# Kernel optimization log

Measured on AMD Instinct MI355X. Metric: run time of the kernel, lower is better.

The kernel has to match this reference:

```python
import math
import jax, jax.numpy as jnp
from jax import lax

D_MODEL = 1024
BATCH = 4
SEQ = 8192
DEPTH = 2

GRID_W = 64
CTX_LEN = 256
N_BRANCH = 4
BRANCH_WIDTH = 256
POOL_WIDTH = 256
POOL_GROUPS = 4
POOL_GROUP_DIM = POOL_WIDTH // POOL_GROUPS
POOL_WINDOWS = (2, 4, 8, 16)
NA_HEADS = 4
NA_HEAD_DIM = 64
NA_WIDTH = NA_HEADS * NA_HEAD_DIM
NA_ROWS = 8
NA_COLS = 16
DIFF_HEADS = 4
DIFF_HEAD_DIM = 32
DIFF_QK_WIDTH = DIFF_HEADS * 2 * DIFF_HEAD_DIM
DIFF_V_WIDTH = DIFF_HEADS * 2 * DIFF_HEAD_DIM
MLA_HEADS = 4
MLA_NOPE_DIM = 64
MLA_ROPE_DIM = 32
MLA_V_DIM = 64
MLA_Q_RANK = 256
MLA_KV_RANK = 128
FFN_HIDDEN = 2816
N_ADA = 9
ROPE_BASE = 10000.0
Q_BLOCK = 128
NORM_EPS = 1e-6
NEG_INF = -1e30
MIX_SPLITS = (POOL_WIDTH, NA_WIDTH, NA_WIDTH, NA_WIDTH, DIFF_QK_WIDTH, DIFF_QK_WIDTH, DIFF_V_WIDTH, MLA_Q_RANK, MLA_KV_RANK, MLA_ROPE_DIM, N_BRANCH * D_MODEL)
MIX_IN_WIDTH = sum(MIX_SPLITS)


def rmsnorm(x, g):
    xf = x.astype(jnp.float32)
    y = xf * lax.rsqrt(jnp.mean(xf * xf, axis=-1, keepdims=True) + NORM_EPS)
    return (y * g.astype(jnp.float32)).astype(x.dtype)


def modulate(xn, shift, scale):
    return xn * (1 + scale) + shift


def swiglu(x, w_in, w_out):
    a, b = jnp.split(x @ w_in, 2, axis=-1)
    return (jax.nn.silu(a) * b) @ w_out


def split_heads(t, h):
    b, n, _ = t.shape
    return t.reshape(b, n, h, -1).transpose(0, 2, 1, 3)


def merge_heads(t):
    b, h, n, d = t.shape
    return t.transpose(0, 2, 1, 3).reshape(b, n, h * d)


def split_mix(proj):
    points, acc = [], 0
    for w in MIX_SPLITS[:-1]:
        acc += w
        points.append(acc)
    return jnp.split(proj, points, axis=-1)


def rope_tables(n, rot_dim):
    t = jnp.arange(n, dtype=jnp.int32)
    pos = jnp.stack([t // GRID_W, t % GRID_W], axis=0).astype(jnp.float32)
    half = rot_dim // 2
    inv = ROPE_BASE ** (-jnp.arange(0, half, 2, dtype=jnp.float32) / half)
    ang = pos[:, :, None] * inv
    return jnp.cos(ang), jnp.sin(ang)


def apply_axial_rope(x, cos, sin):
    half = x.shape[-1] // 2
    quarter = half // 2
    outs = []
    for a in range(2):
        xa = x[..., a * half:(a + 1) * half].astype(jnp.float32)
        x1, x2 = xa[..., :quarter], xa[..., quarter:]
        outs.append(x1 * cos[a] - x2 * sin[a])
        outs.append(x1 * sin[a] + x2 * cos[a])
    return jnp.concatenate(outs, axis=-1).astype(x.dtype)


def sweep_query_blocks(fn, q, axis):
    n = q.shape[axis]
    nb = n // Q_BLOCK
    qb = q.reshape(q.shape[:axis] + (nb, Q_BLOCK) + q.shape[axis + 1:])
    qb = jnp.moveaxis(qb, axis, 0)
    out = lax.map(fn, qb)
    out = jnp.moveaxis(out, 0, 2)
    return out.reshape(out.shape[:2] + (n, out.shape[-1]))


def softmax_attend(q, k, v, scale):
    s = jnp.einsum('bhqd,bhkd->bhqk', q, k).astype(jnp.float32) * scale
    p = jax.nn.softmax(s, axis=-1).astype(v.dtype)
    return jnp.einsum('bhqk,bhkd->bhqd', p, v)


def centred_mean_minus_self(u, w):
    n = u.shape[1]
    cs = jnp.cumsum(u.astype(jnp.float32), axis=1)
    cs = jnp.pad(cs, ((0, 0), (1, 0), (0, 0)))
    i = jnp.arange(n)
    lo = jnp.clip(i - w // 2, 0, n)
    hi = jnp.clip(i - w // 2 + w, 0, n)
    cnt = (hi - lo).astype(jnp.float32)
    mean = (cs[:, hi] - cs[:, lo]) / cnt[None, :, None]
    return mean.astype(u.dtype) - u


def pool_mixer(u, w_grp, scale):
    b, n, _ = u.shape
    ug = u.reshape(b, n, POOL_GROUPS, POOL_GROUP_DIM)
    pooled = jnp.stack([centred_mean_minus_self(ug[:, :, g], w) for g, w in enumerate(POOL_WINDOWS)], axis=2)
    y = jnp.einsum('bngc,gce->bnge', pooled, w_grp).reshape(b, n, POOL_WIDTH)
    return y * scale


def neighbourhood_attention(q, k, v, kc, vc, rpb):
    b, h, n, dh = q.shape
    rows = n // GRID_W
    kr = min(NA_ROWS, rows)
    scale = dh ** -0.5
    r = jnp.arange(rows)
    key_rows = jnp.clip(r - kr // 2, 0, rows - kr)[:, None] + jnp.arange(kr)[None, :]
    j = jnp.arange(GRID_W)
    col_start = jnp.clip(j - NA_COLS // 2, 0, GRID_W - NA_COLS)
    col_ok = (j[None, :] >= col_start[:, None]) & (j[None, :] < col_start[:, None] + NA_COLS)
    dr = key_rows - r[:, None]
    dc = jnp.clip(j[None, :] - j[:, None] + NA_COLS - 1, 0, 2 * NA_COLS - 2)
    bias = jnp.take(rpb[:, dr + NA_ROWS - 1], dc, axis=-1).astype(jnp.float32)
    bias = jnp.where(col_ok, bias, NEG_INF).transpose(0, 1, 3, 2, 4)
    qg = q.reshape(b, h, rows, GRID_W, dh)
    kg = k.reshape(b, h, rows, GRID_W, dh)[:, :, key_rows]
    vg = v.reshape(b, h, rows, GRID_W, dh)[:, :, key_rows]
    s_loc = jnp.einsum('bhrqd,bhrikd->bhrqik', qg, kg).astype(jnp.float32) * scale + bias[None]
    s_ctx = jnp.einsum('bhrqd,bhld->bhrql', qg, kc).astype(jnp.float32) * scale
    n_loc = kr * GRID_W
    s = jnp.concatenate([s_loc.reshape(b, h, rows, GRID_W, n_loc), s_ctx], axis=-1)
    p = jax.nn.softmax(s, axis=-1).astype(v.dtype)
    p_loc = p[..., :n_loc].reshape(b, h, rows, GRID_W, kr, GRID_W)
    out = jnp.einsum('bhrqik,bhrikd->bhrqd', p_loc, vg) + jnp.einsum('bhrql,bhld->bhrqd', p[..., n_loc:], vc)
    return out.reshape(b, h, n, dh)


def diff_heads(t):
    b, n, _ = t.shape
    return t.reshape(b, n, DIFF_HEADS, 2, DIFF_HEAD_DIM).transpose(0, 2, 3, 1, 4)


def diff_attend(q, k, v, lam):
    s = jnp.einsum('bhcqd,bhckd->bhcqk', q, k).astype(jnp.float32) * DIFF_HEAD_DIM ** -0.5
    p = jax.nn.softmax(s, axis=-1)
    w = (p[:, :, 0] - lam * p[:, :, 1]).astype(v.dtype)
    return jnp.einsum('bhqk,bhke->bhqe', w, v)


def mla_project(qa, kva, kr, lp, rope):
    q = split_heads(rmsnorm(qa, lp['mla_q_norm_g']) @ lp['mla_w_qb'], MLA_HEADS)
    kv = split_heads(rmsnorm(kva, lp['mla_kv_norm_g']) @ lp['mla_w_kvb'], MLA_HEADS)
    q_nope, q_rope = q[..., :MLA_NOPE_DIM], q[..., MLA_NOPE_DIM:]
    k_nope, v = kv[..., :MLA_NOPE_DIM], kv[..., MLA_NOPE_DIM:]
    kr = kr[:, None]
    if rope is not None:
        q_rope = apply_axial_rope(q_rope, *rope)
        kr = apply_axial_rope(kr, *rope)
    q = jnp.concatenate([q_nope, q_rope], axis=-1)
    k = jnp.concatenate([k_nope, jnp.broadcast_to(kr, k_nope.shape[:-1] + (MLA_ROPE_DIM,))], axis=-1)
    return q, k, v


def merge_branches(ys, gate, w_branch, w_out):
    b, n, _ = gate.shape
    g = jax.nn.sigmoid(gate).reshape(b, n, N_BRANCH, D_MODEL)
    merged = g[:, :, 0] * (ys[0] @ w_branch[0])
    for i in range(1, N_BRANCH):
        merged = merged + g[:, :, i] * (ys[i] @ w_branch[i])
    return merged @ w_out


def token_mixing(u, uc, lp, lam_init, rope_diff, rope_mla, ctx_out):
    (a_pool, a_nq, a_nk, a_nv, a_dq, a_dk, a_dv, a_mq, a_mkv, a_mkr, a_gate) = split_mix(u @ lp['mix_w_in'])
    (c_pool, c_nq, c_nk, c_nv, c_dq, c_dk, c_dv, c_mq, c_mkv, c_mkr, c_gate) = split_mix(uc @ lp['mix_w_in'])
    y_pool = pool_mixer(a_pool, lp['pool_w'], lp['pool_scale'])
    nk_c, nv_c = split_heads(c_nk, NA_HEADS), split_heads(c_nv, NA_HEADS)
    y_na = merge_heads(neighbourhood_attention(split_heads(a_nq, NA_HEADS), split_heads(a_nk, NA_HEADS), split_heads(a_nv, NA_HEADS), nk_c, nv_c, lp['na_rpb']))
    dl = lp['diff_lambda'].astype(jnp.float32)
    lam = jnp.exp(jnp.sum(dl[0] * dl[1])) - jnp.exp(jnp.sum(dl[2] * dl[3])) + lam_init
    dq = apply_axial_rope(diff_heads(a_dq), *rope_diff)
    dk = apply_axial_rope(diff_heads(a_dk), *rope_diff)
    dv = split_heads(a_dv, DIFF_HEADS)
    dq_c, dk_c, dv_c = diff_heads(c_dq), diff_heads(c_dk), split_heads(c_dv, DIFF_HEADS)
    dk_all = jnp.concatenate([dk, dk_c], axis=3)
    dv_all = jnp.concatenate([dv, dv_c], axis=2)
    d_out = sweep_query_blocks(lambda qb: diff_attend(qb, dk_all, dv_all, lam), dq, axis=3)
    def diff_post(o):
        return merge_heads(rmsnorm(o, lp['diff_subln_g']) * (1.0 - lam_init))
    y_diff = diff_post(d_out)
    mla_scale = (MLA_NOPE_DIM + MLA_ROPE_DIM) ** -0.5
    mq, mk, mv = mla_project(a_mq, a_mkv, a_mkr, lp, rope_mla)
    mq_c, mk_c, mv_c = mla_project(c_mq, c_mkv, c_mkr, lp, None)
    mk_all = jnp.concatenate([mk, mk_c], axis=2)
    mv_all = jnp.concatenate([mv, mv_c], axis=2)
    y_mla = merge_heads(sweep_query_blocks(lambda qb: softmax_attend(qb, mk_all, mv_all, mla_scale), mq, axis=2))
    y = merge_branches([y_pool, y_na, y_diff, y_mla], a_gate, lp['branch_w_out'], lp['mix_w_out'])
    if not ctx_out:
        return y, None
    yc_pool = pool_mixer(c_pool, lp['pool_w'], lp['pool_scale'])
    yc_na = merge_heads(softmax_attend(split_heads(c_nq, NA_HEADS), nk_c, nv_c, NA_HEAD_DIM ** -0.5))
    yc_diff = diff_post(diff_attend(dq_c, dk_c, dv_c, lam))
    yc_mla = merge_heads(softmax_attend(mq_c, mk_c, mv_c, mla_scale))
    yc = merge_branches([yc_pool, yc_na, yc_diff, yc_mla], c_gate, lp['branch_w_out'], lp['mix_w_out'])
    return y, yc


def trunk_layer(h, hc, ada_lat, ada_ctx, lp, lam_init, rope_diff, rope_mla, ctx_out):
    m = jnp.split(ada_lat[:, None, :], N_ADA, axis=-1)
    mc = jnp.split(ada_ctx[None, :], N_ADA, axis=-1)

    def ffn_update(t, mod, sub, ffn_idx):
        tn = modulate(rmsnorm(t, lp['norm_g'][sub]), mod[3 * sub], mod[3 * sub + 1])
        return t + 0.5 * mod[3 * sub + 2] * swiglu(tn, lp['ffn_w_in'][ffn_idx], lp['ffn_w_out'][ffn_idx])

    h = ffn_update(h, m, 0, 0)
    hc = ffn_update(hc, mc, 0, 0)
    u = modulate(rmsnorm(h, lp['norm_g'][1]), m[3], m[4])
    uc = modulate(rmsnorm(hc, lp['norm_g'][1]), mc[3], mc[4])
    y, yc = token_mixing(u, uc, lp, lam_init, rope_diff, rope_mla, ctx_out)
    h = h + m[5] * y
    h = ffn_update(h, m, 2, 1)
    if ctx_out:
        hc = hc + mc[5] * yc
        hc = ffn_update(hc, mc, 2, 1)
    return h, hc


def setup_inputs(seed: int = 0) -> dict:
    key = jax.random.key(seed)
# ... rest of the reference not shown
```

## Files before the change

kernel.hip:

```cpp
#include <hip/hip_runtime.h>
#include <hip/hip_cooperative_groups.h>
#include <cstdio>
namespace cg = cooperative_groups;

#define LAS __attribute__((address_space(3)))
typedef unsigned short bf16_t;
typedef short bf16x8 __attribute__((ext_vector_type(8)));
typedef short s16x4 __attribute__((ext_vector_type(4)));
typedef float f32x4 __attribute__((ext_vector_type(4)));
typedef float f32x16 __attribute__((ext_vector_type(16)));
typedef unsigned u32x4 __attribute__((ext_vector_type(4)));
typedef unsigned u32x2 __attribute__((ext_vector_type(2)));

#ifndef PROBE_MASK
#define PROBE_MASK 0
#endif
#ifndef N_LAUNCH_MODE
#define N_LAUNCH_MODE 1
#endif

constexpr int RL = 32768, RA = 33792, FH = 2816;
constexpr int PJW = 2304;
constexpr int C_NQ = 256, C_NK = 512, C_NV = 768, C_DQ = 1024, C_DK = 1280, C_DV = 1536, C_MQ = 1792, C_MKV = 2048, C_MKR = 2176;
constexpr float LOG2E = 1.4426950408889634f;
constexpr float NEPS = 1e-6f;
constexpr int XCD_BAR_WORDS_C = 3456;

constexpr size_t SZ_W1 = 2ull * 5632 * 1024 * 2, SZ_W2 = 2ull * 1024 * 2816 * 2, SZ_WM = 6400ull * 1024 * 2, SZ_WL = 1024ull * 384 * 2, SZ_WB = 4ull * 1024 * 256 * 2, SZ_WO = 1024ull * 1024 * 2;
constexpr size_t OFF_W1 = 0, OFF_W2 = OFF_W1 + SZ_W1, OFF_WM = OFF_W2 + SZ_W2, OFF_WL = OFF_WM + SZ_WM, OFF_WB = OFF_WL + SZ_WL, OFF_WO = OFF_WB + SZ_WB;
constexpr size_t OFF_HC = OFF_WO + SZ_WO;
constexpr size_t OFF_MOD = OFF_HC + 1024ull * 1024 * 4;
constexpr size_t OFF_ROPE = OFF_MOD + 2ull * 5 * 9216 * 4;
constexpr size_t OFF_RSTD = OFF_ROPE + 128 * 8 * 8;
constexpr size_t OFF_A = OFF_RSTD + (size_t)RA * 2 * 4;
constexpr size_t OFF_B = OFF_A + (size_t)RA * 1024 * 2;
constexpr size_t OFF_C = OFF_B + (size_t)RA * PJW * 2;
constexpr size_t OFF_D = OFF_C + (size_t)RA * 4096;
constexpr size_t OFF_MK = OFF_D + (size_t)RA * 384 * 2, OFF_MV = OFF_MK + (size_t)RA * 384 * 2;
constexpr size_t OFF_BAR = OFF_D + (size_t)RA * 1024 * 2;
constexpr size_t WS_END = OFF_BAR + XCD_BAR_WORDS_C * 4;

struct Params {
    const float *x, *c, *ctx, *c_ctx, *ada_w, *ada_b, *norm_g, *ffn_w_in, *ffn_w_out, *mix_w_in, *pool_w, *pool_scale, *na_rpb, *diff_lambda, *diff_subln_g,
        *mla_q_norm_g, *mla_kv_norm_g, *mla_w_qb, *mla_w_kvb, *branch_w_out, *mix_w_out, *final_norm_g;
    float* out; unsigned char* ws;
    int ph_lo, ph_hi;
};

typedef const __attribute__((address_space(4))) Params* PK;

__device__ __forceinline__ unsigned cvt_pk_bf16(float lo, float hi) { unsigned r; asm volatile("v_cvt_pk_bf16_f32 %0, %1, %2" : "=v"(r) : "v"(lo), "v"(hi)); return r; }
__device__ __forceinline__ float bf_lo(unsigned u) { return __uint_as_float(u << 16); }
__device__ __forceinline__ float bf_hi(unsigned u) { return __uint_as_float(u & 0xffff0000u); }
__device__ __forceinline__ float fast_exp2(float x) { return __builtin_amdgcn_exp2f(x); }
__device__ __forceinline__ float fast_rcp(float x) { return __builtin_amdgcn_rcpf(x); }
__device__ __forceinline__ float sigmoidf_(float x) { return fast_rcp(1.0f + fast_exp2(-x * LOG2E)); }
__device__ __forceinline__ float shflx(float v, int m) {
    int lane = __builtin_amdgcn_mbcnt_hi(~0u, __builtin_amdgcn_mbcnt_lo(~0u, 0)); asm volatile("" : "+v"(lane));
    return __int_as_float(__builtin_amdgcn_ds_bpermute((lane ^ m) << 2, __float_as_int(v)));
}
__device__ __forceinline__ float wave_sum(float v) {
    v += shflx(v, 32); v += shflx(v, 16); v += shflx(v, 8); v += shflx(v, 4); v += shflx(v, 2); v += shflx(v, 1); return v;
}
__device__ __forceinline__ int opaque_tid() { int t = threadIdx.x; asm volatile("" : "+v"(t)); return t; }
__device__ __forceinline__ int opaque_bid() { int t = blockIdx.x; asm volatile("" : "+s"(t)); return t; }
__device__ __forceinline__ int opaque_gdim() { int t = gridDim.x; asm volatile("" : "+s"(t)); return t; }
__device__ __forceinline__ int clampi(int v, int lo, int hi) { return v < lo ? lo : (v > hi ? hi : v); }

#define XB_TMO      128
#define XB_XCNT(j)  (256  + 64 * (j))
#define XB_XSUB(j)  (1280 + 64 * (j))
#define XB_XGEN(j)  (2304 + 64 * (j))
#define XB_TOP      3328
#define XB_TOPGEN   3392
#define XCD_BAR_WORDS 3456
#define XB_SPIN_CAP (1u << 20)
__device__ __forceinline__ unsigned xb_ld(unsigned* p)              { return __hip_atomic_load(p, __ATOMIC_RELAXED, __HIP_MEMORY_SCOPE_AGENT); }
__device__ __forceinline__ unsigned xb_add(unsigned* p, unsigned v) { return __hip_atomic_fetch_add(p, v, __ATOMIC_RELAXED, __HIP_MEMORY_SCOPE_AGENT); }
__device__ __forceinline__ unsigned xb_xcc_id() { return (unsigned)__builtin_amdgcn_s_getreg((3 << 11) | 20) & 0xFu; }
#define XB_SPIN(cond, bar) do { unsigned _sp = 0; while (cond) { __builtin_amdgcn_s_sleep(1); \
    if ((++_sp & 255u) == 0u) { if (xb_ld(&(bar)[XB_TMO])) break; if (_sp > XB_SPIN_CAP) { atomicAdd(&(bar)[XB_TMO], 1u); break; } } } } while (0)
__device__ __forceinline__ void xcd_barrier_post(unsigned* bar) { if (opaque_tid() == 0) (void)xb_add(&bar[XB_XCNT(xb_xcc_id())], 1u); }
__device__ __forceinline__ void xcd_barrier_complete(unsigned* bar, unsigned x, unsigned& nloc, unsigned& nx) {
    const unsigned G = gridDim.x;
    unsigned sum, cnt, mine, sp = 0u;
    for (;;) {
        sum = 0u; cnt = 0u; mine = 0u;
#pragma unroll
        for (unsigned j = 0; j < 16; ++j) { const unsigned c = xb_ld(&bar[XB_XCNT(j)]); sum += c; cnt += (c > 0u) ? 1u : 0u; mine = (j == x) ? c : mine; }
        if (sum == G) break;
        __builtin_amdgcn_s_sleep(1);
        if ((++sp & 255u) == 0u) { if (xb_ld(&bar[XB_TMO])) break; if (sp > XB_SPIN_CAP) { atomicAdd(&bar[XB_TMO], 1u); break; } }
    }
    nloc = mine > 0u ? mine : 1u; nx = cnt > 0u ? cnt : 1u;
}
__device__ __forceinline__ void xcd_barrier(unsigned* bar, volatile LAS unsigned* st) {
    asm volatile("s_waitcnt vmcnt(0)" ::: "memory");
    __syncthreads();
    if (opaque_tid() == 0) {
        const unsigned x = xb_xcc_id();
        __builtin_amdgcn_s_waitcnt(0);
        unsigned nloc = st[0], nx = st[1];
        if (nloc == 0u) { xcd_barrier_complete(bar, x, nloc, nx); st[0] = nloc; st[1] = nx; }
        const unsigned old = xb_add(&bar[XB_XSUB(x)], 1u);
        const unsigned gen = old / nloc;
        if (old + 1u == (gen + 1u) * nloc) {
            __builtin_amdgcn_fence(__ATOMIC_RELEASE, "agent");
            asm volatile("s_waitcnt vmcnt(0)" ::: "memory");
            const unsigned og = xb_add(&bar[XB_TOP], 1u);
            const unsigned tg = og / nx;
            if (og + 1u == (tg + 1u) * nx) xb_add(&bar[XB_TOPGEN], 1u);
            else XB_SPIN(xb_ld(&bar[XB_TOPGEN]) == tg, bar);
            __builtin_amdgcn_fence(__ATOMIC_ACQUIRE, "agent");
            xb_add(&bar[XB_XGEN(x)], 1u);
            asm volatile("s_waitcnt vmcnt(0)" ::: "memory");
        } else {
            XB_SPIN(xb_ld(&bar[XB_XGEN(x)]) == gen, bar);
            __builtin_amdgcn_fence(__ATOMIC_ACQUIRE, "agent");
            asm volatile("s_waitcnt vmcnt(0)" ::: "memory");
        }
    }
    __syncthreads();
}

namespace pg8 {
constexpr int BM = 256, BK = 64, HALF = 128, HTB = HALF * BK * 2, STAGE_BYTES = 8 * HTB, NXCD = 8, WGM = 8;
__device__ __forceinline__ int lds_byte(int r, int c) { const int st = (r >> 4) * 2 + (c >> 5), rr = r & 15, cc = c & 31, ob = rr * 64 + cc * 2; return st * 1024 + (ob ^ (((ob >> 9) & 1) << 5)); }
__device__ __forceinline__ void stage_rc(int b, int& R, int& C) { const int st = b / 1024, sb = b % 1024, swz = sb ^ (((sb >> 9) & 1) << 5); R = (st >> 1) * 16 + swz / 64; C = (st & 1) * 32 + (swz % 64) / 2; }
__device__ __forceinline__ int perm32(int rho) { const int n = rho >> 4, i = rho & 15; return 8 * (i >> 2) + 4 * n + (i & 3); }
struct Unit { int pm, pn; };
struct Gemm { const bf16_t* A; const bf16_t* Bt; int M, N, K, lda, ldb; };
struct StaticOrder {
    int nM, nN, nwg, G, c;
    __device__ void init(int M, int N, int G_, int c_) { nM = M / BM; nN = N / BM; nwg = nM * nN; G = G_; c = c_; }
// ... 360 lines not shown
    for (int row = gw; row < nrows; row += nw) {
        const bool lat = row < RL;
        const float* sp = lat ? srcL + (size_t)row * 1024 : srcC + (size_t)(row - RL) * 1024;
        const float* mp = mod + (lat ? (row >> 13) : 4) * 9216;
        f32x4 v[4]; float ss = 0.f;
#pragma unroll
        for (int j = 0; j < 4; ++j) { v[j] = *(const f32x4*)(sp + 256 * j + 4 * lane); ss += v[j][0] * v[j][0] + v[j][1] * v[j][1] + v[j][2] * v[j][2] + v[j][3] * v[j][3]; }
        if (cpyL) { float* cp = lat ? cpyL + (size_t)row * 1024 : cpyC + (size_t)(row - RL) * 1024;
#pragma unroll
            for (int j = 0; j < 4; ++j) *(f32x4*)(cp + 256 * j + 4 * lane) = v[j]; }
        ss = wave_sum(ss);
        const float rstd = rsqrtf(ss * (1.0f / 1024.0f) + NEPS);
#pragma unroll
        for (int j = 0; j < 4; ++j) {
            const int col = 256 * j + 4 * lane;
            const f32x4 gg = *(const f32x4*)(g + col), sh = *(const f32x4*)(mp + col), sc = *(const f32x4*)(mp + 1024 + col);
            float o[4];
#pragma unroll
            for (int e = 0; e < 4; ++e) o[e] = (v[j][e] * rstd * gg[e]) * (1.0f + sc[e]) + sh[e];
            u32x2 w; w.x = cvt_pk_bf16(o[0], o[1]); w.y = cvt_pk_bf16(o[2], o[3]);
            *(u32x2*)(TN + (size_t)row * 1024 + col) = w;
        }
    }
}
__device__ void final_norm_phase(float* H, const float* g) {
    const int tid_ = opaque_tid(); const int lane = tid_ & 63, gw = opaque_bid() * 8 + (tid_ >> 6), nw = opaque_gdim() * 8;
    for (int row = gw; row < RL; row += nw) {
        float* sp = H + (size_t)row * 1024; f32x4 v[4]; float ss = 0.f;
#pragma unroll
        for (int j = 0; j < 4; ++j) { v[j] = *(const f32x4*)(sp + 256 * j + 4 * lane); ss += v[j][0] * v[j][0] + v[j][1] * v[j][1] + v[j][2] * v[j][2] + v[j][3] * v[j][3]; }
        ss = wave_sum(ss);
        const float rstd = rsqrtf(ss * (1.0f / 1024.0f) + NEPS);
#pragma unroll
        for (int j = 0; j < 4; ++j) { const f32x4 gg = *(const f32x4*)(g + 256 * j + 4 * lane); *(f32x4*)(sp + 256 * j + 4 * lane) = v[j] * rstd * gg; }
    }
}

__device__ void prep_phase(PK p) {
    unsigned char* ws = p->ws;
    bf16_t* PJ = (bf16_t*)(ws + OFF_B); bf16_t* YB = (bf16_t*)(ws + OFF_A); bf16_t* MK = (bf16_t*)(ws + OFF_MK); float* RSTD = (float*)(ws + OFF_RSTD);
    const float2* RT = (const float2*)(ws + OFF_ROPE);
    const int tid_ = opaque_tid(); const int lane = tid_ & 63, gw = opaque_bid() * 8 + (tid_ >> 6), nw = opaque_gdim() * 8;
    for (int row = gw; row < RA; row += nw) {
        const bool lat = row < RL;
        int t, n; if (lat) { t = row & 8191; n = 8192; } else { t = (row - RL) & 255; n = 256; }
        const int sbase = row - t;
        bf16_t* prow = PJ + (size_t)row * PJW;
        {
            const int wdw = 2 << (lane >> 4); const int lo = max(t - wdw / 2, 0), hi = min(t - wdw / 2 + wdw, n);
            float s0 = 0.f, s1 = 0.f, s2 = 0.f, s3 = 0.f;
            for (int tt = lo; tt < hi; ++tt) { const u32x2 v = *(const u32x2*)(PJ + (size_t)(sbase + tt) * PJW + 4 * lane); s0 += bf_lo(v.x); s1 += bf_hi(v.x); s2 += bf_lo(v.y); s3 += bf_hi(v.y); }
            const float ic = 1.0f / (float)(hi - lo); const u32x2 sv = *(const u32x2*)(prow + 4 * lane);
            u32x2 w; w.x = cvt_pk_bf16(s0 * ic - bf_lo(sv.x), s1 * ic - bf_hi(sv.x)); w.y = cvt_pk_bf16(s2 * ic - bf_lo(sv.y), s3 * ic - bf_hi(sv.y));
            *(u32x2*)(YB + (size_t)row * 1024 + 4 * lane) = w;
        }
        {
            const u32x2 q = *(const u32x2*)(prow + C_MQ + 4 * lane); const unsigned kv = *(const unsigned*)(prow + C_MKV + 2 * lane);
            float sq = bf_lo(q.x) * bf_lo(q.x) + bf_hi(q.x) * bf_hi(q.x) + bf_lo(q.y) * bf_lo(q.y) + bf_hi(q.y) * bf_hi(q.y);
            float sk = bf_lo(kv) * bf_lo(kv) + bf_hi(kv) * bf_hi(kv);
            sq = wave_sum(sq); sk = wave_sum(sk);
            if (lane == 0) { RSTD[row * 2] = rsqrtf(sq * (1.0f / 256.0f) + NEPS); RSTD[row * 2 + 1] = rsqrtf(sk * (1.0f / 128.0f) + NEPS); }
        }
        if (lane < 34) {
            const bool iskr = lane >= 32; const int a = lane & 1;
            bf16_t* ep = iskr ? prow + C_MKR + a * 16 : prow + ((lane >> 4) ? C_DK : C_DQ) + ((lane >> 1) & 7) * 32 + a * 16;
            const u32x4 e0 = *(const u32x4*)ep, e1 = *(const u32x4*)(ep + 8);
            float x1[8], x2[8];
            x1[0] = bf_lo(e0.x); x1[1] = bf_hi(e0.x); x1[2] = bf_lo(e0.y); x1[3] = bf_hi(e0.y); x1[4] = bf_lo(e0.z); x1[5] = bf_hi(e0.z); x1[6] = bf_lo(e0.w); x1[7] = bf_hi(e0.w);
            x2[0] = bf_lo(e1.x); x2[1] = bf_hi(e1.x); x2[2] = bf_lo(e1.y); x2[3] = bf_hi(e1.y); x2[4] = bf_lo(e1.z); x2[5] = bf_hi(e1.z); x2[6] = bf_lo(e1.w); x2[7] = bf_hi(e1.w);
            if (lat) { const int pos = a ? (t & 63) : (t >> 6);
#pragma unroll
                for (int i = 0; i < 8; ++i) { const float2 cs = RT[pos * 8 + i]; const float o1 = x1[i] * cs.x - x2[i] * cs.y, o2 = x1[i] * cs.y + x2[i] * cs.x; x1[i] = o1; x2[i] = o2; } }
            u32x4 w0, w1; w0.x = cvt_pk_bf16(x1[0], x1[1]); w0.y = cvt_pk_bf16(x1[2], x1[3]); w0.z = cvt_pk_bf16(x1[4], x1[5]); w0.w = cvt_pk_bf16(x1[6], x1[7]);
            w1.x = cvt_pk_bf16(x2[0], x2[1]); w1.y = cvt_pk_bf16(x2[2], x2[3]); w1.z = cvt_pk_bf16(x2[4], x2[5]); w1.w = cvt_pk_bf16(x2[6], x2[7]);
            if (iskr) {
#pragma unroll
                for (int hh = 0; hh < 4; ++hh) { bf16_t* kp = MK + (size_t)row * 384 + hh * 96 + 64 + a * 16; *(u32x4*)kp = w0; *(u32x4*)(kp + 8) = w1; }
            } else if (lat) { *(u32x4*)ep = w0; *(u32x4*)(ep + 8) = w1; }
        }
    }
}

#define MFMA32(a, b, c) __builtin_amdgcn_mfma_f32_32x32x16_bf16((a), (b), (c), 0, 0, 0)
template <int MODE>
__device__ __forceinline__ void attn_item(PK p, int l, LAS unsigned char* lds, int b, int h, int qb, bool ctxq, float lam, float lam_init) {
    constexpr int NCOMP = (MODE == 1) ? 2 : 1, NKS = (MODE == 0) ? 4 : ((MODE == 1) ? 2 : 6), KW = NCOMP * NKS * 16, KCH = KW / 8, KSTR = KW * 2 + 16, VSTR = 192;
    constexpr int KBUF = 64 * KSTR, VBUF = 64 * VSTR, BUFSZ = KBUF + VBUF, BIAS_OFF = 2 * BUFSZ;
    const int tid = opaque_tid(), w = tid >> 6, lane = tid & 63, g = lane >> 5, l32 = lane & 31;
    unsigned char* ws = p->ws;
    const bf16_t* PJ = (const bf16_t*)(ws + OFF_B);
    const bf16_t *Qp, *Kp, *Vp; int ldq, ldk, ldv, outoff; float scale;
    if (MODE == 0) { Qp = PJ + C_NQ + 64 * h; Kp = PJ + C_NK + 64 * h; Vp = PJ + C_NV + 64 * h; ldq = ldk = ldv = PJW; outoff = 256 + 64 * h; scale = 0.125f; }
    else if (MODE == 1) { Qp = PJ + C_DQ + 64 * h; Kp = PJ + C_DK + 64 * h; Vp = PJ + C_DV + 64 * h; ldq = ldk = ldv = PJW; outoff = 512 + 64 * h; scale = 0.17677669529663687f; }
    else { Qp = (const bf16_t*)(ws + OFF_D) + 96 * h; Kp = (const bf16_t*)(ws + OFF_MK) + 96 * h; Vp = (const bf16_t*)(ws + OFF_MV) + 64 * h; ldq = ldk = 384; ldv = 256; outoff = 768 + 64 * h; scale = 0.10206207261596575f; }
    const float cs = scale * LOG2E;
    int qrow0, loc0, nloc;
    if (ctxq) { qrow0 = RL + b * 256; loc0 = 0; nloc = 0; }
    else { qrow0 = b * 8192 + qb * 256;
        if (MODE == 0) { const int r0 = qb * 4; loc0 = clampi(r0 - 4, 0, 120); nloc = clampi(r0 - 1, 0, 120) + 8 - loc0; } else { loc0 = 0; nloc = 128; } }
    const int nt = nloc + 4;
    const bool nabias = (MODE == 0) && !ctxq;
    const int rw = qb * 4 + (w >> 1), sw = clampi(rw - 4, 0, 120);
    const int jq = 32 * (w & 1) + l32, cst = clampi(jq - 8, 0, 48);
    if (nabias && tid < 465) ((LAS float*)(lds + BIAS_OFF))[tid] = p->na_rpb[(size_t)(l * 4 + h) * 465 + tid] * LOG2E;

    const size_t qrow = (size_t)qrow0 + 32 * w + l32;
    bf16x8 qf[NCOMP * NKS];
#pragma unroll
    for (int i = 0; i < NCOMP * NKS; ++i) qf[i] = *(const bf16x8*)(Qp + qrow * ldq + 16 * i + 8 * g);

    const int kr0 = tid / KCH, kc0 = tid % KCH, kr1 = (tid + 512) / KCH, kc1 = (tid + 512) % KCH, vr = tid >> 3, vc = tid & 7;
    const bool hask1 = (KCH == 12) && (tid < 256);
    u32x4 rk0, rk1 = (u32x4){0u, 0u, 0u, 0u}, rv;
#define TILE_ROW(t) ((t) < nloc ? (b * 8192 + 64 * (loc0 + (t))) : (RL + b * 256 + 64 * ((t) - nloc)))
#define LOAD_TILE(t) do { const size_t _tb = (size_t)TILE_ROW(t); rk0 = *(const u32x4*)(Kp + (_tb + kr0) * ldk + kc0 * 8); \
        if (hask1) rk1 = *(const u32x4*)(Kp + (_tb + kr1) * ldk + kc1 * 8); rv = *(const u32x4*)(Vp + (_tb + vr) * ldv + vc * 8); } while (0)
#define STORE_TILE(buf) do { LAS unsigned char* _kb = lds + (buf) * BUFSZ; *(LAS u32x4*)(_kb + kr0 * KSTR + kc0 * 16) = rk0; \
        if (hask1) *(LAS u32x4*)(_kb + kr1 * KSTR + kc1 * 16) = rk1; *(LAS u32x4*)(_kb + KBUF + vr * VSTR + vc * 16) = rv; } while (0)

    float mrun[NCOMP], lsum[NCOMP]; f32x16 O[NCOMP][2];
#pragma unroll
    for (int c = 0; c < NCOMP; ++c) { mrun[c] = -1e30f; lsum[c] = 0.f;
#pragma unroll
        for (int dt = 0; dt < 2; ++dt)
#pragma unroll
            for (int r = 0; r < 16; ++r) O[c][dt][r] = 0.f; }

    LOAD_TILE(0); STORE_TILE(0); __syncthreads();
    const int koff = l32 * KSTR + g * 16;
    const int i16 = lane & 15, tq = i16 >> 2, tp = i16 & 3, blk = (lane >> 4) & 1;
    const int voff = (4 * g + tq) * VSTR + (16 * blk + 4 * tp) * 2;

    for (int t = 0; t < nt; ++t) {
        const bool more = (t + 1 < nt);
        if (more) LOAD_TILE(t + 1);
        bool active = true; int krow = 0;
        if (nabias && t < nloc) { krow = loc0 + t; active = (krow >= sw) && (krow < sw + 8); }
        if (active) {
            LAS unsigned char* Kb = lds + (t & 1) * BUFSZ; LAS unsigned char* Vb = Kb + KBUF;
            bf16x8 pf[NCOMP][2][2];
#pragma unroll
            for (int c = 0; c < NCOMP; ++c) {
                f32x16 S[2];
#pragma unroll
                for (int kt = 0; kt < 2; ++kt) {
#pragma unroll
                    for (int r = 0; r < 16; ++r) S[kt][r] = 0.f;
#pragma unroll
                    for (int ks = 0; ks < NKS; ++ks) { const bf16x8 kf = *(const LAS bf16x8*)(Kb + koff + kt * 32 * KSTR + (c * NKS + ks) * 32); S[kt] = MFMA32(kf, qf[c * NKS + ks], S[kt]); }
                }
                float mx = -1e30f;
                if (nabias && t < nloc) {
                    const LAS float* bt = (const LAS float*)(lds + BIAS_OFF) + (krow - rw + 7) * 31;
#pragma unroll
                    for (int kt = 0; kt < 2; ++kt)
#pragma unroll
                        for (int r = 0; r < 16; ++r) { const int jk = 32 * kt + (r & 3) + 8 * (r >> 2) + 4 * g; const bool ok = (jk >= cst) && (jk < cst + 16);
                            const float bv = bt[clampi(jk - jq + 15, 0, 30)]; const float xv = ok ? (S[kt][r] * cs + bv) : -1e30f; S[kt][r] = xv; mx = fmaxf(mx, xv); }
                } else {
#pragma unroll
                    for (int kt = 0; kt < 2; ++kt)
#pragma unroll
                        for (int r = 0; r < 16; ++r) { const float xv = S[kt][r] * cs; S[kt][r] = xv; mx = fmaxf(mx, xv); }
                }
                mx = fmaxf(mx, shflx(mx, 32));
                const float mnew = fmaxf(mrun[c], mx);
                if (__any(mnew > mrun[c])) {
                    const float alpha = fast_exp2(mrun[c] - mnew); lsum[c] *= alpha;
#pragma unroll
                    for (int dt = 0; dt < 2; ++dt)
#pragma unroll
                        for (int r = 0; r < 16; ++r) O[c][dt][r] *= alpha;
                    mrun[c] = mnew;
                }
                float rs = 0.f;
#pragma unroll
                for (int kt = 0; kt < 2; ++kt)
#pragma unroll
                    for (int r = 0; r < 16; ++r) { const float pv = fast_exp2(S[kt][r] - mnew); S[kt][r] = pv; rs += pv; }
                lsum[c] += rs;
#pragma unroll
                for (int kt = 0; kt < 2; ++kt)
#pragma unroll
                    for (int s = 0; s < 2; ++s) { u32x4 pk; pk.x = cvt_pk_bf16(S[kt][8 * s], S[kt][8 * s + 1]); pk.y = cvt_pk_bf16(S[kt][8 * s + 2], S[kt][8 * s + 3]);
                        pk.z = cvt_pk_bf16(S[kt][8 * s + 4], S[kt][8 * s + 5]); pk.w = cvt_pk_bf16(S[kt][8 * s + 6], S[kt][8 * s + 7]); pf[c][kt][s] = __builtin_bit_cast(bf16x8, pk); }
            }
#pragma unroll
            for (int kt = 0; kt < 2; ++kt)
#pragma unroll
                for (int s = 0; s < 2; ++s)
#pragma unroll
                    for (int dt = 0; dt < 2; ++dt) {
                        LAS unsigned char* vp = Vb + voff + (32 * kt + 16 * s) * VSTR + dt * 64;
                        const s16x4 lo = __builtin_amdgcn_ds_read_tr16_b64_v4i16((LAS s16x4*)vp);
                        const s16x4 hi = __builtin_amdgcn_ds_read_tr16_b64_v4i16((LAS s16x4*)(vp + 8 * VSTR));
                        const bf16x8 vf = __builtin_shufflevector(lo, hi, 0, 1, 2, 3, 4, 5, 6, 7);
#pragma unroll
                        for (int c = 0; c < NCOMP; ++c) O[c][dt] = MFMA32(vf, pf[c][kt][s], O[c][dt]);
                    }
        }
        if (more) STORE_TILE((t + 1) & 1);
        __syncthreads();
    }
#undef TILE_ROW
#undef LOAD_TILE
#undef STORE_TILE
    float inv[NCOMP];
#pragma unroll
    for (int c = 0; c < NCOMP; ++c) { const float lt = lsum[c] + shflx(lsum[c], 32); inv[c] = 1.0f / lt; }
    bf16_t* op = (bf16_t*)(ws + OFF_A) + qrow * 1024 + outoff;
    if (MODE == 1) {
        const float li1 = lam * inv[NCOMP - 1]; float ss = 0.f;
#pragma unroll
        for (int dt = 0; dt < 2; ++dt)
#pragma unroll
            for (int r = 0; r < 16; ++r) { const float o = O[0][dt][r] * inv[0] - li1 * O[NCOMP - 1][dt][r]; O[0][dt][r] = o; ss += o * o; }
        ss += shflx(ss, 32);
        const float rstd = rsqrtf(ss * (1.0f / 64.0f) + NEPS) * (1.0f - lam_init);
        const float* sg = p->diff_subln_g + l * 64;
#pragma unroll
        for (int dt = 0; dt < 2; ++dt)
#pragma unroll
            for (int rq = 0; rq < 4; ++rq) { const int dv = 32 * dt + 8 * rq + 4 * g; const f32x4 gg = *(const f32x4*)(sg + dv);
                u32x2 wv; wv.x = cvt_pk_bf16(O[0][dt][4 * rq] * rstd * gg[0], O[0][dt][4 * rq + 1] * rstd * gg[1]); wv.y = cvt_pk_bf16(O[0][dt][4 * rq + 2] * rstd * gg[2], O[0][dt][4 * rq + 3] * rstd * gg[3]);
                *(u32x2*)(op + dv) = wv; }
    } else {
#pragma unroll
        for (int dt = 0; dt < 2; ++dt)
#pragma unroll
            for (int rq = 0; rq < 4; ++rq) { const int dv = 32 * dt + 8 * rq + 4 * g;
                u32x2 wv; wv.x = cvt_pk_bf16(O[0][dt][4 * rq] * inv[0], O[0][dt][4 * rq + 1] * inv[0]); wv.y = cvt_pk_bf16(O[0][dt][4 * rq + 2] * inv[0], O[0][dt][4 * rq + 3] * inv[0]);
                *(u32x2*)(op + dv) = wv; }
    }
}

__device__ void attn_phase(PK p, int l, LAS unsigned char* lds) {
    const float lam_init = (l == 0) ? 0.2f : 0.35550906759502f;
    const float* dl = p->diff_lambda + l * 128;
    float d01 = 0.f, d23 = 0.f;
    for (int i = 0; i < 32; ++i) { d01 += dl[i] * dl[32 + i]; d23 += dl[64 + i] * dl[96 + i]; }
    const float lam = expf(d01) - expf(d23) + lam_init;
    const int nItems = 1536 + (l == 0 ? 48 : 0);
    for (int it = opaque_bid(); it < nItems; it += opaque_gdim()) {
        if (it < 1536) {
            const int ty = it >> 9, idx = it & 511, b = idx >> 7, h = (idx >> 5) & 3, qb = idx & 31;
            if (ty == 0) attn_item<1>(p, l, lds, b, h, qb, false, lam, lam_init);
            else if (ty == 1) attn_item<2>(p, l, lds, b, h, qb, false, lam, lam_init);
            else attn_item<0>(p, l, lds, b, h, qb, false, lam, lam_init);
        } else {
            const int idx = it - 1536, ty = idx >> 4, b = (idx >> 2) & 3, h = idx & 3;
            if (ty == 0) attn_item<1>(p, l, lds, b, h, 0, true, lam, lam_init);
            else if (ty == 1) attn_item<2>(p, l, lds, b, h, 0, true, lam, lam_init);
            else attn_item<0>(p, l, lds, b, h, 0, true, lam, lam_init);
        }
    }
}

constexpr int PH_PER_LAYER = 14, N_PHASES = 2 * PH_PER_LAYER + 1;

__device__ __forceinline__ void run_phase(PK p, int ph, LAS unsigned char* lds, float rcoef) {
    unsigned char* ws = p->ws;
    pg8::StaticOrder S;
    if (ph == N_PHASES - 1) { final_norm_phase(p->out, p->final_norm_g); return; }
    int l = ph / PH_PER_LAYER; const int q = ph % PH_PER_LAYER;
#define OPQL asm volatile("" : "+s"(l))
#define HC ((float*)(ws + OFF_HC))
#define MOD ((const float*)(ws + OFF_MOD) + (size_t)l * 5 * 9216)
#define TN ((bf16_t*)(ws + OFF_A))
#define HID ((bf16_t*)(ws + OFF_B))
#define Mlate ((l == 0) ? RA : RL)
    switch (q) {
    case 0: OPQL; layer_prep_phase(p, l, lds); break;
    case 1: OPQL; if (l == 0) norm_mod_phase(p->x, p->ctx, p->out, HC, p->norm_g + (l * 3 + 0) * 1024, MOD, TN, RA);
            else norm_mod_phase(p->out, HC, nullptr, nullptr, p->norm_g + (l * 3 + 0) * 1024, MOD, TN, RA); break;
    case 2: case 12: { OPQL; const int f = (q == 2) ? 0 : 1; const int M = (q == 2) ? RA : Mlate;
        pg8::Gemm g{TN, (const bf16_t*)(ws + OFF_W1) + (size_t)f * 5632 * 1024, M, 5632, 1024, 1024, 1024}; S.init(M, 5632, opaque_gdim(), opaque_bid());
        EpiSwiglu E{HID}; pg8::gemm_phase(lds, g, S, E); } break;
    case 3: case 13: { OPQL; const int f = (q == 3) ? 0 : 1; const int M = (q == 3) ? RA : Mlate;
        pg8::Gemm g{HID, (const bf16_t*)(ws + OFF_W2) + (size_t)f * 1024 * FH, M, 1024, FH, FH, FH}; S.init(M, 1024, opaque_gdim(), opaque_bid());
        EpiResid E{p->out, HC, MOD + (q == 3 ? 2 : 8) * 1024, 0.5f * rcoef}; pg8::gemm_phase(lds, g, S, E); } break;
    case 4: OPQL; norm_mod_phase(p->out, HC, nullptr, nullptr, p->norm_g + (l * 3 + 1) * 1024, MOD + 3 * 1024, TN, RA); break;
    case 5: { OPQL; pg8::Gemm g{TN, (const bf16_t*)(ws + OFF_WM), RA, 6400, 1024, 1024, 1024}; S.init(RA, 6400, opaque_gdim(), opaque_bid());
        EpiPJ E{(bf16_t*)(ws + OFF_B), ws + OFF_C}; pg8::gemm_phase(lds, g, S, E); } break;
    case 6: prep_phase(p); break;
    case 7: { OPQL; pg8::Gemm g{(const bf16_t*)(ws + OFF_B) + C_MQ, (const bf16_t*)(ws + OFF_WL), RA, 1024, 384, PJW, 384}; S.init(RA, 1024, opaque_gdim(), opaque_bid());
        EpiMLA E{(bf16_t*)(ws + OFF_D), (bf16_t*)(ws + OFF_MK), (bf16_t*)(ws + OFF_MV), (const float*)(ws + OFF_RSTD), (const float2*)(ws + OFF_ROPE)}; pg8::gemm_phase(lds, g, S, E); } break;
    case 8: OPQL; attn_phase(p, l, lds); break;
    case 9: { OPQL; pg8::Gemm g{(const bf16_t*)(ws + OFF_A), (const bf16_t*)(ws + OFF_WB), Mlate, 1024, 1024, 1024, 1024}; S.init(Mlate, 1024, opaque_gdim(), opaque_bid());
        EpiMerge E{ws + OFF_C, (bf16_t*)(ws + OFF_D)}; pg8::gemm_phase(lds, g, S, E); } break;
    case 10: { OPQL; pg8::Gemm g{(const bf16_t*)(ws + OFF_D), (const bf16_t*)(ws + OFF_WO), Mlate, 1024, 1024, 1024, 1024}; S.init(Mlate, 1024, opaque_gdim(), opaque_bid());
        EpiResid E{p->out, HC, MOD + 5 * 1024, rcoef}; pg8::gemm_phase(lds, g, S, E); } break;
    case 11: OPQL; norm_mod_phase(p->out, HC, nullptr, nullptr, p->norm_g + (l * 3 + 2) * 1024, MOD + 6 * 1024, TN, Mlate); break;
    }
#undef OPQL
#undef HC
#undef MOD
#undef TN
#undef HID
#undef Mlate
}

__global__ void __launch_bounds__(512, 2) fwd_megakernel(Params p) {
    extern __shared__ __attribute__((aligned(16))) unsigned char shm[];
    LAS unsigned char* lds = (LAS unsigned char*)shm;
#if N_LAUNCH_MODE == 1
    cg::grid_group grid = cg::this_grid();
    const int ph_lo = p.ph_lo, ph_hi = p.ph_hi;
    volatile LAS unsigned* st = (volatile LAS unsigned*)(lds + pg8::STAGE_BYTES);
    unsigned* bar = (unsigned*)(p.ws + OFF_BAR);
    if (opaque_tid() < 4) st[opaque_tid()] = 0u;
    if (opaque_bid() == 0) for (int i = opaque_tid(); i < XCD_BAR_WORDS; i += 512) bar[i] = 0u;
    __syncthreads();
    for (int ph = ph_lo; ph < ph_hi; ++ph) {
        const int qq = ph % PH_PER_LAYER;
        const int nrep = (PROBE_MASK && ph < N_PHASES - 1 && qq != 6 && ((PROBE_MASK >> qq) & 1)) ? 2 : 1;
        for (int rep = 0; rep < nrep; ++rep) {
// ... 40 lines not shown
```

Measured before the change: 7.754 ms.

## Stagger PV MFMA across waves with triple-buffered K/V tiles in attention

Moves K/V staging in LDS from double to triple buffering. For diff and MLA attention modes, the upper half of the waves defer the P·V MFMAs of one tile into the next iteration, after its QK MFMAs, so the softmax VALU work of some waves overlaps the matrix work of others. Other changes: Q is pre-scaled by the softmax scale at load, the bf16 pack becomes a compiler builtin instead of inline asm, and the exp/rowsum and rescale loops are vectorised. This costs more LDS, more registers for held P fragments, an extra block barrier, and adds a bf16 rounding of the scaled Q.

```diff
diff --git a/kernel.hip b/kernel.hip
--- a/kernel.hip
+++ b/kernel.hip
@@ -49,7 +49,9 @@
 
 typedef const __attribute__((address_space(4))) Params* PK;
 
-__device__ __forceinline__ unsigned cvt_pk_bf16(float lo, float hi) { unsigned r; asm volatile("v_cvt_pk_bf16_f32 %0, %1, %2" : "=v"(r) : "v"(lo), "v"(hi)); return r; }
+typedef float f32x2_ __attribute__((ext_vector_type(2)));
+typedef __bf16 bf16x2_ __attribute__((ext_vector_type(2)));
+__device__ __forceinline__ unsigned cvt_pk_bf16(float lo, float hi) { const f32x2_ v = {lo, hi}; return __builtin_bit_cast(unsigned, __builtin_convertvector(v, bf16x2_)); }
 __device__ __forceinline__ float bf_lo(unsigned u) { return __uint_as_float(u << 16); }
 __device__ __forceinline__ float bf_hi(unsigned u) { return __uint_as_float(u & 0xffff0000u); }
 __device__ __forceinline__ float fast_exp2(float x) { return __builtin_amdgcn_exp2f(x); }
@@ -576,10 +578,12 @@
 }
 
 #define MFMA32(a, b, c) __builtin_amdgcn_mfma_f32_32x32x16_bf16((a), (b), (c), 0, 0, 0)
+typedef float f32x2 __attribute__((ext_vector_type(2)));
 template <int MODE>
 __device__ __forceinline__ void attn_item(PK p, int l, LAS unsigned char* lds, int b, int h, int qb, bool ctxq, float lam, float lam_init) {
     constexpr int NCOMP = (MODE == 1) ? 2 : 1, NKS = (MODE == 0) ? 4 : ((MODE == 1) ? 2 : 6), KW = NCOMP * NKS * 16, KCH = KW / 8, KSTR = KW * 2 + 16, VSTR = 192;
-    constexpr int KBUF = 64 * KSTR, VBUF = 64 * VSTR, BUFSZ = KBUF + VBUF, BIAS_OFF = 2 * BUFSZ;
+    constexpr int KBUF = 64 * KSTR, VBUF = 64 * VSTR, BUFSZ = KBUF + VBUF, BIAS_OFF = 3 * BUFSZ;
+    constexpr bool STAG = (MODE != 0);
     const int tid = opaque_tid(), w = tid >> 6, lane = tid & 63, g = lane >> 5, l32 = lane & 31;
     unsigned char* ws = p->ws;
     const bf16_t* PJ = (const bf16_t*)(ws + OFF_B);
@@ -594,6 +598,7 @@
         if (MODE == 0) { const int r0 = qb * 4; loc0 = clampi(r0 - 4, 0, 120); nloc = clampi(r0 - 1, 0, 120) + 8 - loc0; } else { loc0 = 0; nloc = 128; } }
     const int nt = nloc + 4;
     const bool nabias = (MODE == 0) && !ctxq;
+    const bool late = STAG && (w >= 4);
     const int rw = qb * 4 + (w >> 1), sw = clampi(rw - 4, 0, 120);
     const int jq = 32 * (w & 1) + l32, cst = clampi(jq - 8, 0, 48);
     if (nabias && tid < 465) ((LAS float*)(lds + BIAS_OFF))[tid] = p->na_rpb[(size_t)(l * 4 + h) * 465 + tid] * LOG2E;
@@ -601,7 +606,12 @@
     const size_t qrow = (size_t)qrow0 + 32 * w + l32;
     bf16x8 qf[NCOMP * NKS];
 #pragma unroll
-    for (int i = 0; i < NCOMP * NKS; ++i) qf[i] = *(const bf16x8*)(Qp + qrow * ldq + 16 * i + 8 * g);
+    for (int i = 0; i < NCOMP * NKS; ++i) {
+        const u32x4 raw = *(const u32x4*)(Qp + qrow * ldq + 16 * i + 8 * g);
+        u32x4 sc4; sc4.x = cvt_pk_bf16(bf_lo(raw.x) * cs, bf_hi(raw.x) * cs); sc4.y = cvt_pk_bf16(bf_lo(raw.y) * cs, bf_hi(raw.y) * cs);
+        sc4.z = cvt_pk_bf16(bf_lo(raw.z) * cs, bf_hi(raw.z) * cs); sc4.w = cvt_pk_bf16(bf_lo(raw.w) * cs, bf_hi(raw.w) * cs);
+        qf[i] = __builtin_bit_cast(bf16x8, sc4);
+    }
 
     const int kr0 = tid / KCH, kc0 = tid % KCH, kr1 = (tid + 512) / KCH, kc1 = (tid + 512) % KCH, vr = tid >> 3, vc = tid & 7;
     const bool hask1 = (KCH == 12) && (tid < 256);
@@ -619,30 +629,49 @@
         for (int dt = 0; dt < 2; ++dt)
 #pragma unroll
             for (int r = 0; r < 16; ++r) O[c][dt][r] = 0.f; }
+    bf16x8 P[NCOMP][2][2];
+#pragma unroll
+    for (int c = 0; c < NCOMP; ++c)
+#pragma unroll
+        for (int kt = 0; kt < 2; ++kt)
+#pragma unroll
+            for (int s2 = 0; s2 < 2; ++s2) P[c][kt][s2] = (bf16x8){0, 0, 0, 0, 0, 0, 0, 0};
 
     LOAD_TILE(0); STORE_TILE(0); __syncthreads();
     const int koff = l32 * KSTR + g * 16;
     const int i16 = lane & 15, tq = i16 >> 2, tp = i16 & 3, blk = (lane >> 4) & 1;
     const int voff = (4 * g + tq) * VSTR + (16 * blk + 4 * tp) * 2;
-
+#define PV_TILE(buf) do { LAS unsigned char* _vb = lds + (buf) * BUFSZ + KBUF + voff; \
+        _Pragma("unroll") for (int kt = 0; kt < 2; ++kt) { bf16x8 vf[2][2]; \
+            _Pragma("unroll") for (int s2 = 0; s2 < 2; ++s2) _Pragma("unroll") for (int dt = 0; dt < 2; ++dt) { LAS unsigned char* vp = _vb + (32 * kt + 16 * s2) * VSTR + dt * 64; \
+                const s16x4 lo = __builtin_amdgcn_ds_read_tr16_b64_v4i16((LAS s16x4*)vp); const s16x4 hi = __builtin_amdgcn_ds_read_tr16_b64_v4i16((LAS s16x4*)(vp + 8 * VSTR)); \
+                vf[s2][dt] = __builtin_shufflevector(lo, hi, 0, 1, 2, 3, 4, 5, 6, 7); } \
+            _Pragma("unroll") for (int s2 = 0; s2 < 2; ++s2) _Pragma("unroll") for (int dt = 0; dt < 2; ++dt) _Pragma("unroll") for (int c = 0; c < NCOMP; ++c) O[c][dt] = MFMA32(vf[s2][dt], P[c][kt][s2], O[c][dt]); } } while (0)
+
+    bool pend = false; int pbuf = 0, cbuf = 0;
     for (int t = 0; t < nt; ++t) {
         const bool more = (t + 1 < nt);
         if (more) LOAD_TILE(t + 1);
         bool active = true; int krow = 0;
         if (nabias && t < nloc) { krow = loc0 + t; active = (krow >= sw) && (krow < sw + 8); }
         if (active) {
-            LAS unsigned char* Kb = lds + (t & 1) * BUFSZ; LAS unsigned char* Vb = Kb + KBUF;
-            bf16x8 pf[NCOMP][2][2];
+            LAS unsigned char* Kb = lds + cbuf * BUFSZ + koff;
+            f32x16 S[NCOMP][2];
+#pragma unroll
+            for (int c = 0; c < NCOMP; ++c)
+#pragma unroll
+                for (int kt = 0; kt < 2; ++kt) {
+                    bf16x8 kf[NKS];
+#pragma unroll
+                    for (int ks = 0; ks < NKS; ++ks) kf[ks] = *(const LAS bf16x8*)(Kb + kt * 32 * KSTR + (c * NKS + ks) * 32);
+#pragma unroll
+                    for (int r = 0; r < 16; ++r) S[c][kt][r] = 0.f;
+#pragma unroll
+                    for (int ks = 0; ks < NKS; ++ks) S[c][kt] = MFMA32(kf[ks], qf[c * NKS + ks], S[c][kt]);
+                }
+            if (STAG && late && pend) PV_TILE(pbuf);
 #pragma unroll
             for (int c = 0; c < NCOMP; ++c) {
-                f32x16 S[2];
-#pragma unroll
-                for (int kt = 0; kt < 2; ++kt) {
-#pragma unroll
-                    for (int r = 0; r < 16; ++r) S[kt][r] = 0.f;
-#pragma unroll
-                    for (int ks = 0; ks < NKS; ++ks) { const bf16x8 kf = *(const LAS bf16x8*)(Kb + koff + kt * 32 * KSTR + (c * NKS + ks) * 32); S[kt] = MFMA32(kf, qf[c * NKS + ks], S[kt]); }
-                }
                 float mx = -1e30f;
                 if (nabias && t < nloc) {
                     const LAS float* bt = (const LAS float*)(lds + BIAS_OFF) + (krow - rw + 7) * 31;
@@ -650,52 +679,41 @@
                     for (int kt = 0; kt < 2; ++kt)
 #pragma unroll
                         for (int r = 0; r < 16; ++r) { const int jk = 32 * kt + (r & 3) + 8 * (r >> 2) + 4 * g; const bool ok = (jk >= cst) && (jk < cst + 16);
-                            const float bv = bt[clampi(jk - jq + 15, 0, 30)]; const float xv = ok ? (S[kt][r] * cs + bv) : -1e30f; S[kt][r] = xv; mx = fmaxf(mx, xv); }
+                            const float bv = bt[clampi(jk - jq + 15, 0, 30)]; const float xv = ok ? (S[c][kt][r] + bv) : -1e30f; S[c][kt][r] = xv; mx = fmaxf(mx, xv); }
                 } else {
 #pragma unroll
                     for (int kt = 0; kt < 2; ++kt)
 #pragma unroll
-                        for (int r = 0; r < 16; ++r) { const float xv = S[kt][r] * cs; S[kt][r] = xv; mx = fmaxf(mx, xv); }
+                        for (int r = 0; r < 16; r += 2) mx = fmaxf(fmaxf(mx, S[c][kt][r]), S[c][kt][r + 1]);
                 }
                 mx = fmaxf(mx, shflx(mx, 32));
                 const float mnew = fmaxf(mrun[c], mx);
                 if (__any(mnew > mrun[c])) {
                     const float alpha = fast_exp2(mrun[c] - mnew); lsum[c] *= alpha;
 #pragma unroll
-                    for (int dt = 0; dt < 2; ++dt)
-#pragma unroll
-                        for (int r = 0; r < 16; ++r) O[c][dt][r] *= alpha;
+                    for (int dt = 0; dt < 2; ++dt) O[c][dt] *= alpha;
                     mrun[c] = mnew;
                 }
-                float rs = 0.f;
+                f32x2 rs2 = (f32x2){0.f, 0.f}; const f32x2 m2 = (f32x2){mnew, mnew};
 #pragma unroll
                 for (int kt = 0; kt < 2; ++kt)
 #pragma unroll
-                    for (int r = 0; r < 16; ++r) { const float pv = fast_exp2(S[kt][r] - mnew); S[kt][r] = pv; rs += pv; }
-                lsum[c] += rs;
-#pragma unroll
-                for (int kt = 0; kt < 2; ++kt)
-#pragma unroll
-                    for (int s = 0; s < 2; ++s) { u32x4 pk; pk.x = cvt_pk_bf16(S[kt][8 * s], S[kt][8 * s + 1]); pk.y = cvt_pk_bf16(S[kt][8 * s + 2], S[kt][8 * s + 3]);
-                        pk.z = cvt_pk_bf16(S[kt][8 * s + 4], S[kt][8 * s + 5]); pk.w = cvt_pk_bf16(S[kt][8 * s + 6], S[kt][8 * s + 7]); pf[c][kt][s] = __builtin_bit_cast(bf16x8, pk); }
+                    for (int s2 = 0; s2 < 2; ++s2) { u32x4 pk;
+#pragma unroll
+                        for (int e = 0; e < 4; ++e) { const f32x2 d = (f32x2){S[c][kt][8 * s2 + 2 * e], S[c][kt][8 * s2 + 2 * e + 1]} - m2;
+                            f32x2 ev; ev.x = fast_exp2(d.x); ev.y = fast_exp2(d.y); rs2 += ev; pk[e] = cvt_pk_bf16(ev.x, ev.y); }
+                        P[c][kt][s2] = __builtin_bit_cast(bf16x8, pk); }
+                lsum[c] += rs2.x + rs2.y;
             }
-#pragma unroll
-            for (int kt = 0; kt < 2; ++kt)
-#pragma unroll
-                for (int s = 0; s < 2; ++s)
-#pragma unroll
-                    for (int dt = 0; dt < 2; ++dt) {
-                        LAS unsigned char* vp = Vb + voff + (32 * kt + 16 * s) * VSTR + dt * 64;
-                        const s16x4 lo = __builtin_amdgcn_ds_read_tr16_b64_v4i16((LAS s16x4*)vp);
-                        const s16x4 hi = __builtin_amdgcn_ds_read_tr16_b64_v4i16((LAS s16x4*)(vp + 8 * VSTR));
-                        const bf16x8 vf = __builtin_shufflevector(lo, hi, 0, 1, 2, 3, 4, 5, 6, 7);
-#pragma unroll
-                        for (int c = 0; c < NCOMP; ++c) O[c][dt] = MFMA32(vf, pf[c][kt][s], O[c][dt]);
-                    }
-        }
-        if (more) STORE_TILE((t + 1) & 1);
+            if (!(STAG && late)) PV_TILE(cbuf); else { pend = true; pbuf = cbuf; }
+        }
+        const int nbuf = (cbuf == 2) ? 0 : cbuf + 1;
+        if (more) STORE_TILE(nbuf);
         __syncthreads();
-    }
+        cbuf = nbuf;
+    }
+    if (STAG && late && pend) PV_TILE(pbuf);
+#undef PV_TILE
 #undef TILE_ROW
 #undef LOAD_TILE
 #undef STORE_TILE
@@ -726,6 +744,7 @@
                 u32x2 wv; wv.x = cvt_pk_bf16(O[0][dt][4 * rq] * inv[0], O[0][dt][4 * rq + 1] * inv[0]); wv.y = cvt_pk_bf16(O[0][dt][4 * rq + 2] * inv[0], O[0][dt][4 * rq + 3] * inv[0]);
                 *(u32x2*)(op + dv) = wv; }
     }
+    __syncthreads();
 }
 
 __device__ void attn_phase(PK p, int l, LAS unsigned char* lds) {
```

Result: no change. 7.627 ms (-1.6%).
